# Kernel tuning notes

Hardware: AMD Instinct MI355X
Metric: run time of the kernel (lower is better)

The kernel has to match this reference:

```python
"""Hybrid parallel-branch diffusion backbone: DEPTH layers over latent tokens with a context prefix.

Inputs:
  x      (BATCH, SEQ, D_MODEL)      noisy latent tokens on a flattened grid (row = t // GRID_W, col = t % GRID_W)
  c      (BATCH, D_MODEL)           per-sample conditioning vector (timestep + pooled condition)
  ctx    (BATCH, CTX_LEN, D_MODEL)  context tokens (no grid, no position)
  c_ctx  (D_MODEL,)                 learned constant conditioning vector for context tokens
  per-layer parameters stacked along a leading DEPTH axis.
Output:
  (BATCH, SEQ, D_MODEL) latent stream after the final RMSNorm.

Each layer: adaLN-modulated RMSNorm -> one combined input projection whose columns feed four parallel
mixers (GQA attention with qk-RMSNorm and 2-D axial rotary, short gated conv, grouped 2-D Fourier
mixing, multi-scale centred pooling) plus four per-channel sigmoid branch gates -> per-branch
projections to D_MODEL -> gated sum -> one output projection -> adaLN gate + residual; then an
adaLN-modulated ConvFFN (gated MLP with centred depthwise width-3 conv) + residual. Context tokens go
through the same weights, modulated by c_ctx, and only read context; latent queries attend to latent
plus all context keys in one softmax.
"""
import jax, jax.numpy as jnp
from jax import lax

D_MODEL = 1024
BATCH = 8
SEQ = 2048
DEPTH = 2

CTX_LEN = 256
GRID_W = 64
NORM_EPS = 1e-6

N_HEADS = 8
N_KV_HEADS = 2
HEAD_DIM = 64
Q_GROUP = N_HEADS // N_KV_HEADS
Q_WIDTH = N_HEADS * HEAD_DIM
KV_WIDTH = N_KV_HEADS * HEAD_DIM
ROPE_THETA = 10000.0
AXIS_PAIRS = HEAD_DIM // 4
Q_BLOCK = 128

SC_WIDTH = 256
FOURIER_GROUPS = 4
FOURIER_WIDTH = 256
FOURIER_GROUP = FOURIER_WIDTH // FOURIER_GROUPS
POOL_WINDOWS = (2, 4, 8, 16)
POOL_WIDTH = 256
POOL_GROUP = POOL_WIDTH // len(POOL_WINDOWS)

N_BRANCHES = 4
D_FF = 2816

OFF_Q = 0
OFF_K = OFF_Q + Q_WIDTH
OFF_V = OFF_K + KV_WIDTH
OFF_SC = OFF_V + KV_WIDTH
OFF_F = OFF_SC + 3 * SC_WIDTH
OFF_P = OFF_F + FOURIER_WIDTH
OFF_G = OFF_P + POOL_WIDTH
IN_WIDTH = OFF_G + N_BRANCHES * D_MODEL


def rmsnorm(x, g):
    xf = x.astype(jnp.float32)
    y = xf * lax.rsqrt(jnp.mean(xf * xf, axis=-1, keepdims=True) + NORM_EPS)
    return (y * g.astype(jnp.float32)).astype(x.dtype)


def adaln(cvec, w_mod, b_mod):
    m = jax.nn.silu(cvec) @ w_mod + b_mod
    return m.reshape(cvec.shape[0], 6, D_MODEL)


def modulate(h, shift, scale):
    return h * (1.0 + scale[:, None, :]) + shift[:, None, :]


def dwconv3(x, w):
    xp = jnp.pad(x, ((0, 0), (1, 1), (0, 0)))
    return xp[:, :-2] * w[0] + xp[:, 1:-1] * w[1] + xp[:, 2:] * w[2]


def axial_rope(n):
    rows = n // GRID_W
    row = jnp.repeat(jnp.arange(rows), GRID_W).astype(jnp.float32)
    col = jnp.tile(jnp.arange(GRID_W), rows).astype(jnp.float32)
    inv = ROPE_THETA ** (-jnp.arange(AXIS_PAIRS, dtype=jnp.float32) / AXIS_PAIRS)
    ang = jnp.stack([row[:, None] * inv, col[:, None] * inv], axis=1)
    ang = ang[None, :, None, :, None, :]
    return jnp.cos(ang), jnp.sin(ang)


def apply_rope(x, cos, sin):
    b, n, h, _ = x.shape
    xr = x.astype(jnp.float32).reshape(b, n, h, 2, 2, AXIS_PAIRS)
    rot = jnp.concatenate([-xr[..., 1:2, :], xr[..., 0:1, :]], axis=-2)
    return (xr * cos + rot * sin).reshape(b, n, h, HEAD_DIM).astype(x.dtype)


def kv_heads(z_kv, k_gain):
    b, n, _ = z_kv.shape
    k = rmsnorm(z_kv[..., :KV_WIDTH].reshape(b, n, N_KV_HEADS, HEAD_DIM), k_gain)
    v = z_kv[..., KV_WIDTH:].reshape(b, n, N_KV_HEADS, HEAD_DIM)
    return k, v


def attend_blocked(q, k, v):
    b, n, _, _ = q.shape
    nb = n // Q_BLOCK
    qb = q.reshape(b, nb, Q_BLOCK, N_KV_HEADS, Q_GROUP, HEAD_DIM).transpose(1, 0, 2, 3, 4, 5)
    scale = HEAD_DIM ** -0.5

    def one_block(qq):
        s = jnp.einsum("bqkgd,bskd->bkgqs", qq, k).astype(jnp.float32) * scale
        p = jax.nn.softmax(s, axis=-1).astype(v.dtype)
        return jnp.einsum("bkgqs,bskd->bqkgd", p, v)

    o = lax.map(one_block, qb)
    return o.transpose(1, 0, 2, 3, 4, 5).reshape(b, n, Q_WIDTH)


def pool_minus_identity(x):
    _, n, _ = x.shape
    xf = x.astype(jnp.float32)
    cs = jnp.pad(jnp.cumsum(xf, axis=1), ((0, 0), (1, 0), (0, 0)))
    t = jnp.arange(n)
    outs = []
    for gi, w in enumerate(POOL_WINDOWS):
        left, right = (w - 1) // 2, w // 2
        lo = jnp.maximum(t - left, 0)
        hi = jnp.minimum(t + right + 1, n)
        sl = slice(gi * POOL_GROUP, (gi + 1) * POOL_GROUP)
        csg = cs[..., sl]
        cnt = (hi - lo).astype(jnp.float32)[None, :, None]
        mean = (jnp.take(csg, hi, axis=1) - jnp.take(csg, lo, axis=1)) / cnt
        outs.append(mean - xf[..., sl])
    return jnp.concatenate(outs, axis=-1).astype(x.dtype)


def token_mixers(z, k, v, q_gain, conv_sc, pool_mat, pool_scale,
                 w_br_attn, w_br_sc, w_br_f, w_br_p, w_out, rope, ctx_kv):
    b, n, _ = z.shape
    q = rmsnorm(z[..., OFF_Q:OFF_K].reshape(b, n, N_HEADS, HEAD_DIM), q_gain)
    if rope is not None:
        cos, sin = rope
        q = apply_rope(q, cos, sin)
        k = apply_rope(k, cos, sin)
    if ctx_kv is not None:
        k = jnp.concatenate([k, ctx_kv[0]], axis=1)
        v = jnp.concatenate([v, ctx_kv[1]], axis=1)
    o_attn = attend_blocked(q, k, v) @ w_br_attn
    zs = z[..., OFF_SC:OFF_F]
    gb, gc, xs = zs[..., :SC_WIDTH], zs[..., SC_WIDTH:2 * SC_WIDTH], zs[..., 2 * SC_WIDTH:]
    o_sc = (gb * dwconv3(gc * xs, conv_sc)) @ w_br_sc
    xg = z[..., OFF_F:OFF_P].astype(jnp.float32).reshape(b, n, FOURIER_GROUPS, FOURIER_GROUP)
    xfour = jnp.fft.fft2(xg, axes=(1, 3), norm="ortho").real.astype(z.dtype).reshape(b, n, FOURIER_WIDTH)
    o_f = xfour @ w_br_f
    pooled = pool_minus_identity(z[..., OFF_P:OFF_G]).reshape(b, n, len(POOL_WINDOWS), POOL_GROUP)
    yp = jnp.einsum("bngc,gcd->bngd", pooled, pool_mat).reshape(b, n, POOL_WIDTH) * pool_scale
    o_p = yp @ w_br_p
    g = jax.nn.sigmoid(z[..., OFF_G:].reshape(b, n, N_BRANCHES, D_MODEL))
    y = g[:, :, 0] * o_attn + g[:, :, 1] * o_sc + g[:, :, 2] * o_f + g[:, :, 3] * o_p
    return y @ w_out


def conv_ffn(h, w_up, conv_w, w_down):
    u = dwconv3(h @ w_up, conv_w)
    a, bval = u[..., :D_FF], u[..., D_FF:]
    return (jax.nn.silu(a) * bval) @ w_down


def setup_inputs(seed: int = 0) -> dict:
    key = jax.random.key(seed)
    ks = jax.random.split(key, 24)
    f32 = jnp.float32

    def nrm(k, shape, scale):
        return jax.random.normal(k, shape, f32) * scale

    L, D = DEPTH, D_MODEL
    return {
        "x": nrm(ks[0], (BATCH, SEQ, D), 1.0),
        "c": nrm(ks[1], (BATCH, D), 1.0),
        "ctx": nrm(ks[2], (BATCH, CTX_LEN, D), 1.0),
        "c_ctx": nrm(ks[3], (D,), 1.0),
        "w_mod": nrm(ks[4], (L, D, 6 * D), 0.5 * D ** -0.5),
        "b_mod": nrm(ks[5], (L, 6 * D), 0.02),
        "norm1": 1.0 + nrm(ks[6], (L, D), 0.02),
        "norm2": 1.0 + nrm(ks[7], (L, D), 0.02),
        "w_in": nrm(ks[8], (L, D, IN_WIDTH), D ** -0.5),
        "conv_sc": nrm(ks[9], (L, 3, SC_WIDTH), 3 ** -0.5),
        "qk_gain": 1.0 + nrm(ks[10], (L, 2, HEAD_DIM), 0.02),
        "pool_mat": nrm(ks[11], (L, len(POOL_WINDOWS), POOL_GROUP, POOL_GROUP), POOL_GROUP ** -0.5),
        "pool_scale": 1.0 + nrm(ks[12], (L, POOL_WIDTH), 0.02),
        "w_br_attn": nrm(ks[13], (L, Q_WIDTH, D), Q_WIDTH ** -0.5),
        "w_br_sc": nrm(ks[14], (L, SC_WIDTH, D), SC_WIDTH ** -0.5),
        "w_br_f": nrm(ks[15], (L, FOURIER_WIDTH, D), FOURIER_WIDTH ** -0.5),
        "w_br_p": nrm(ks[16], (L, POOL_WIDTH, D), POOL_WIDTH ** -0.5),
        "w_out": nrm(ks[17], (L, D, D), D ** -0.5),
        "w_up": nrm(ks[18], (L, D, 2 * D_FF), D ** -0.5),
        "w_conv_ffn": nrm(ks[19], (L, 3, 2 * D_FF), 3 ** -0.5),
        "w_down": nrm(ks[20], (L, D_FF, D), D_FF ** -0.5),
        "final_norm": 1.0 + nrm(ks[21], (D,), 0.02),
    }


def reference(x, c, ctx, c_ctx, w_mod, b_mod, norm1, norm2, w_in, conv_sc, qk_gain, pool_mat,
              pool_scale, w_br_attn, w_br_sc, w_br_f, w_br_p, w_out, w_up, w_conv_ffn, w_down, final_norm):
    rope = axial_rope(x.shape[1])
    lat, cx = x, ctx
    for l in range(DEPTH):
        m_lat = adaln(c, w_mod[l], b_mod[l])
        m_ctx = adaln(c_ctx[None], w_mod[l], b_mod[l])
        q_gain, k_gain = qk_gain[l, 0], qk_gain[l, 1]
        mixer_params = (q_gain, conv_sc[l], pool_mat[l], pool_scale[l],
                        w_br_attn[l], w_br_sc[l], w_br_f[l], w_br_p[l], w_out[l])
        last = l == DEPTH - 1

        hc = modulate(rmsnorm(cx, norm1[l]), m_ctx[:, 0], m_ctx[:, 1])
        if last:
            kc, vc = kv_heads(hc @ w_in[l][:, OFF_K:OFF_SC], k_gain)
        else:
            zc = hc @ w_in[l]
            kc, vc = kv_heads(zc[..., OFF_K:OFF_SC], k_gain)

        hl = modulate(rmsnorm(lat, norm1[l]), m_lat[:, 0], m_lat[:, 1])
        zl = hl @ w_in[l]
        kl, vl = kv_heads(zl[..., OFF_K:OFF_SC], k_gain)
        lat = lat + m_lat[:, 2][:, None, :] * token_mixers(zl, kl, vl, *mixer_params, rope, (kc, vc))
        hf = modulate(rmsnorm(lat, norm2[l]), m_lat[:, 3], m_lat[:, 4])
        lat = lat + m_lat[:, 5][:, None, :] * conv_ffn(hf, w_up[l], w_conv_ffn[l], w_down[l])

        if not last:
            cx = cx + m_ctx[:, 2][:, None, :] * token_mixers(zc, kc, vc, *mixer_params, None, None)
            hfc = modulate(rmsnorm(cx, norm2[l]), m_ctx[:, 3], m_ctx[:, 4])
            cx = cx + m_ctx[:, 5][:, None, :] * conv_ffn(hfc, w_up[l], w_conv_ffn[l], w_down[l])
    return rmsnorm(lat, final_norm)
```

## Files before the change

kernel.hip:

```cpp
#include <hip/hip_runtime.h>
#include <hip/hip_cooperative_groups.h>
#include <cstdio>
#include <cstdint>
namespace cg = cooperative_groups;

#define LAS __attribute__((address_space(3)))
#define DI __device__ __forceinline__
typedef unsigned short bf16_t;
typedef short bf16x8 __attribute__((ext_vector_type(8)));
typedef short s16x4 __attribute__((ext_vector_type(4)));
typedef float f32x4 __attribute__((ext_vector_type(4)));
typedef float f32x2_t __attribute__((ext_vector_type(2)));
typedef float f32x16 __attribute__((ext_vector_type(16)));
typedef unsigned u32x4 __attribute__((ext_vector_type(4)));
typedef unsigned u32x2 __attribute__((ext_vector_type(2)));
typedef __bf16 bf16x2_t __attribute__((ext_vector_type(2)));

constexpr int D = 1024, SEQ = 2048, NB = 8, CTXL = 256;
constexpr int ML = NB * SEQ;
constexpr int MC = NB * CTXL;
constexpr int MT = ML + MC;
constexpr int INW = 6144, DFF = 2816, UPW = 5632;
constexpr int NZ = 6400;
constexpr int SKV = SEQ + CTXL;
constexpr float EPS = 1e-6f;

constexpr size_t MiB = 1u << 20;
constexpr size_t WS_CTL = 0;
constexpr size_t WS_MODS = 64 * 1024;
constexpr size_t MODS_BYTES = 2 * 9 * 6144 * 4;
constexpr size_t WS_ROPE = 1 * MiB;
constexpr size_t WS_CX = 2 * MiB;
constexpr size_t WS_FML = 10 * MiB;
constexpr size_t WS_FMC = 26 * MiB;
constexpr size_t WS_WIN = 27 * MiB;
constexpr size_t WS_WBR = WS_WIN + (size_t)NZ * 1024 * 2;
constexpr size_t WS_WOUT = 42 * MiB;
constexpr size_t WS_H = 44 * MiB;
constexpr size_t WS_ACT4 = 44 * MiB;
constexpr size_t WS_ZQ = 89 * MiB;
constexpr size_t WS_ZS = 107 * MiB;
constexpr size_t WS_ZP = 134 * MiB;
constexpr size_t WS_KB = 143 * MiB;
constexpr size_t WS_VT = WS_KB + (size_t)NB * 2 * SKV * 64 * 2;
constexpr size_t WS_YTL = 152 * MiB;
constexpr size_t WS_YTC = 168 * MiB;
constexpr size_t WS_G8 = 170 * MiB;
constexpr size_t WS_PY = 134 * MiB;
constexpr size_t WS_Y = 89 * MiB;
constexpr size_t WS_ACT = 89 * MiB;
constexpr size_t WS_WUP = 226 * MiB;
constexpr size_t WS_WDN = 237 * MiB;
constexpr size_t WS_RAW = 243 * MiB;
constexpr size_t WS_END = 256 * MiB;
static_assert(WS_WBR + 1024 * 1280 * 2 <= WS_WOUT && WS_VT + (size_t)NB * 2 * SKV * 64 * 2 <= WS_YTL, "ws map");
static_assert(WS_G8 + (size_t)MT * 4096 <= WS_WDN + 6 * MiB && WS_RAW + 288ull * 4 * UPW * 2 <= WS_END, "ws map");
static_assert(WS_ACT + (size_t)MT * DFF * 2 <= WS_WUP, "ws map");

constexpr int LDS_BYTES = 131072 + 4096;
#define REP_P2 1
#define REP_DFT 1
#define REP_ATTN 1
#define REP_SCP 1
#define REP_P4 1
#define REP_P7 1
#define REP_NORM 1

DI unsigned cvtpk(float lo, float hi) { f32x2_t v = {lo, hi}; bf16x2_t b = __builtin_convertvector(v, bf16x2_t); return __builtin_bit_cast(unsigned, b); }
DI float bflo(unsigned u) { return __uint_as_float(u << 16); }
DI float bfhi(unsigned u) { return __uint_as_float(u & 0xffff0000u); }
DI float wave_sum(float v) {
#pragma unroll
    for (int o = 1; o < 64; o <<= 1) v += __shfl_xor(v, o);
    return v;
}
DI int tid_() { int t; asm volatile("v_mov_b32 %0, %1" : "=v"(t) : "v"((int)threadIdx.x)); return t; }
DI float sigmoidf_(float v) { return 1.0f / (1.0f + __expf(-v)); }

struct Params { const float* in[22]; float* out; unsigned char* ws; };
typedef const __attribute__((address_space(4))) Params* KP;
DI KP getp() { KP q = (KP)__builtin_amdgcn_kernarg_segment_ptr(); asm volatile("" : "+s"(q)); return q; }

namespace pg8 {
constexpr int BM = 256, BK = 64, HALF = 128, HTB = HALF * BK * 2, STAGE_BYTES = 8 * HTB, NXCD = 8, WGM = 8;
DI int lds_byte(int r, int c) { const int st = (r >> 4) * 2 + (c >> 5), rr = r & 15, cc = c & 31, ob = rr * 64 + cc * 2; return st * 1024 + (ob ^ (((ob >> 9) & 1) << 5)); }
DI void stage_rc(int b, int& R, int& C) { const int st = b / 1024, sb = b % 1024, swz = sb ^ (((sb >> 9) & 1) << 5); R = (st >> 1) * 16 + swz / 64; C = (st & 1) * 32 + (swz % 64) / 2; }
DI int perm32(int rho) { const int n = rho >> 4, i = rho & 15; return 8 * (i >> 2) + 4 * n + (i & 3); }

struct Unit { int pm, pn, koff, nt, tag; };
struct Gemm { const bf16_t* A; const bf16_t* Bt; int lda, ldb; };

struct Sched {
    int nM, nN, nwg, G, c, nx, xpm0, xpn, sub, nt;
    DI void init(int nM_, int nN_, int G_, int c_, int nt_) { nM = nM_; nN = nN_; nwg = nM * nN; G = G_; c = c_; nx = 0; xpm0 = 0; xpn = 0; sub = 1; nt = nt_; }
    DI bool next(int i, Unit& u) const {
        int ti = i, s = 0;
        if (sub == 4) { ti = i >> 2; s = i & 3; }
        const long L = (long)ti * G + c;
        if (L < nwg) {
            int wgid = (int)L; { const int q = nwg / NXCD, r = nwg % NXCD, xcd = wgid % NXCD, off = wgid / NXCD; wgid = (xcd < r ? xcd * (q + 1) : r * (q + 1) + (xcd - r) * q) + off; }
            const int nig = WGM * nN, gid = wgid / nig, fm = gid * WGM, gsz = (nM - fm) < WGM ? (nM - fm) : WGM;
            u.pm = fm + ((wgid % nig) % gsz); u.pn = (wgid % nig) / gsz;
        } else if (L - nwg < nx) { u.pm = xpm0 + (int)(L - nwg); u.pn = xpn; }
        else return false;
        if (sub == 4) { u.tag = s; u.koff = (s == 0) ? 0 : 256 + 256 * s; u.nt = (s == 0) ? 8 : 4; }
        else { u.tag = 0; u.koff = 0; u.nt = nt; }
        return true;
    }
};

typedef f32x4 Acc[2][2][4][2];
DI void zero_acc(Acc& acc) {
#pragma unroll
    for (int a = 0; a < 2; ++a)
#pragma unroll
        for (int b = 0; b < 2; ++b)
#pragma unroll
            for (int m = 0; m < 4; ++m)
#pragma unroll
                for (int n = 0; n < 2; ++n) acc[a][b][m][n] = (f32x4){0.f, 0.f, 0.f, 0.f};
}

template <class Epi, bool ALIGN_EPI>
DI void gemm_phase(LAS unsigned char* lds, const Gemm g, const Sched& S, const Epi& E) {
    int tid; asm volatile("v_mov_b32 %0, %1" : "=v"(tid) : "v"((int)threadIdx.x));
    const int wid = __builtin_amdgcn_readfirstlane(tid >> 6), lane = tid & 63, wr = wid >> 2, wc = wid & 3, fr = lane & 15, fq = lane >> 4;
    unsigned voffA[2], voffB[2];
#pragma unroll
    for (int i = 0; i < 2; ++i) { int R, C; stage_rc(tid * 16 + i * 8192, R, C); const int Rb = Epi::PERM ? ((R & ~31) + perm32(R & 31)) : R;
        voffA[i] = (unsigned)(R * g.lda + C) * 2u; voffB[i] = (unsigned)(Rb * g.ldb + C) * 2u; }
    const size_t kstep = (size_t)(BK * 2);
    const size_t hstepA = (size_t)HALF * g.lda * 2, hstepB = (size_t)HALF * g.ldb * 2;
    const size_t tstepA = 2 * hstepA, tstepB = 2 * hstepB;
    const unsigned ldsw = (unsigned)wid * 1024u;
    const int aoff = lds_byte(wr * 64 + fr, fq * 8), boff = lds_byte(wc * 32 + fr, fq * 8);
#define PG8_SA(b, h) (((b) * 2 + (h)) * HTB)
// ... 14 lines not shown
    { int l2; asm volatile("v_mov_b32 %0, %1" : "=v"(l2) : "v"(lane)); E.init(acc, cur, wr, wc, l2 & 15, l2 >> 4); }
    PG8_WAIT_V(0);
    bf16x8 At[4][2], B0[2][2], B1[2][2];
    const char* cA = (const char*)g.A + (size_t)cur.pm * tstepA + (size_t)cur.koff * 2; const char* cB = (const char*)g.Bt + (size_t)cur.pn * tstepB + (size_t)cur.koff * 2;
    PG8_STAGE(PG8_SB(0, 0), cB, voffB); PG8_STAGE(PG8_SB(0, 1), cB + hstepB, voffB); PG8_STAGE(PG8_SA(0, 0), cA, voffA); PG8_STAGE(PG8_SA(0, 1), cA + hstepA, voffA);
    if (wr == 1) PG8_BAR;
    PG8_WAIT_V(2); PG8_BAR;
    PG8_STAGE(PG8_SB(1, 0), cB + kstep, voffB); PG8_STAGE(PG8_SA(1, 0), cA + kstep, voffA); PG8_STAGE(PG8_SB(1, 1), cB + hstepB + kstep, voffB);
    PG8_WAIT_V(6); PG8_BAR;
    for (;;) {
        const bool has_next = S.next(ui + 1, nxt);
        const char* nA = has_next ? (const char*)g.A + (size_t)nxt.pm * tstepA + (size_t)nxt.koff * 2 : cA;
        const char* nB = has_next ? (const char*)g.Bt + (size_t)nxt.pn * tstepB + (size_t)nxt.koff * 2 : cB;
        const int nt = cur.nt;
        for (int t = 0; t < nt; t += 2) {
            const bool last = (t == nt - 2);
            const char* a1 = cA + (size_t)(t + 1) * kstep;
            const char* a2 = last ? nA : cA + (size_t)(t + 2) * kstep; const char* b2 = last ? nB : cB + (size_t)(t + 2) * kstep;
            const char* a3 = a2 + kstep; const char* b3 = b2 + kstep;
            PG8_LDB(B0, 0, 0); PG8_LDB(B1, 0, 1); PG8_SCHED; PG8_LDA(At, 0, 0); PG8_STAGE(PG8_SA(1, 1), a1 + hstepA, voffA);
            PG8_WAIT_V(8); PG8_WAIT_L(0); PG8_BAR; PG8_MMA(0, 0, At, B0); PG8_MMA(0, 1, At, B1); PG8_BAR; PG8_SCHED;
            PG8_LDA(At, 0, 1); PG8_STAGE(PG8_SB(0, 0), b2, voffB); PG8_STAGE(PG8_SB(0, 1), b2 + hstepB, voffB); PG8_STAGE(PG8_SA(0, 0), a2, voffA);
            PG8_WAIT_V(8); PG8_WAIT_L(0); PG8_BAR; PG8_MMA(1, 0, At, B0); PG8_MMA(1, 1, At, B1); PG8_BAR; PG8_SCHED;
            PG8_LDB(B0, 1, 0); PG8_LDB(B1, 1, 1); PG8_SCHED; PG8_LDA(At, 1, 0); PG8_STAGE(PG8_SA(0, 1), a2 + hstepA, voffA);
            PG8_WAIT_V(8); PG8_WAIT_L(0); PG8_BAR; PG8_MMA(0, 0, At, B0); PG8_MMA(0, 1, At, B1); PG8_BAR; PG8_SCHED;
            PG8_LDA(At, 1, 1); PG8_STAGE(PG8_SB(1, 0), b3, voffB); PG8_STAGE(PG8_SB(1, 1), b3 + hstepB, voffB); PG8_STAGE(PG8_SA(1, 0), a3, voffA);
            PG8_WAIT_V(8); PG8_WAIT_L(0); PG8_BAR; PG8_MMA(1, 0, At, B0); PG8_MMA(1, 1, At, B1); PG8_BAR; PG8_SCHED;
        }
        if constexpr (ALIGN_EPI) { if (wr == 0) PG8_BAR; }
        int l2; asm volatile("v_mov_b32 %0, %1" : "=v"(l2) : "v"(lane));
        E(acc, cur, wr, wc, l2 & 15, l2 >> 4);
        if (!has_next) break;
        E.init(acc, nxt, wr, wc, l2 & 15, l2 >> 4);
        PG8_WAIT_V(0);
        cur = nxt; cA = nA; cB = nB; ++ui;
        if constexpr (ALIGN_EPI) { if (wr == 1) PG8_BAR; }
    }
    PG8_WAIT_V(0);
    if constexpr (!ALIGN_EPI) { if (wr == 0) PG8_BAR; }
    PG8_BAR;
#undef PG8_SA
#undef PG8_SB
#undef PG8_STAGE
#undef PG8_LDA
#undef PG8_LDB
#undef PG8_MMA
#undef PG8_WAIT_V
#undef PG8_WAIT_L
#undef PG8_BAR
#undef PG8_SCHED
}
}
using pg8::Acc; using pg8::Unit;

struct EpiZ {
    static constexpr bool PERM = false;
    bf16_t *ZQ, *ZS, *ZP, *KB, *VT, *YTL, *YTC; unsigned char* G8;
    const float *ropec, *ropes, *qg, *kg;
    DI void init(Acc& acc, const Unit&, int, int, int, int) const { pg8::zero_acc(acc); }
    DI void operator()(Acc& acc, const Unit& u, int wr, int wc, int fr, int fq) const {
        const bool isctx = u.pm >= 64;
        const int pn = u.pn;
        if (pn <= 2) {
            if (pn == 2 && wc >= 2) {
                const int g = wc - 2;
#pragma unroll
                for (int ai = 0; ai < 2; ++ai)
// ... 116 lines not shown
        const unsigned yo = (unsigned)(fr * 1024 + 8 * fq);
#pragma unroll
        for (int ai = 0; ai < 2; ++ai) {
            u32x2 gw[4][2];
#pragma unroll
            for (int m = 0; m < 4; ++m)
#pragma unroll
                for (int bj = 0; bj < 2; ++bj) gw[m][bj] = *(const u32x2*)(ub + ((ai * 128 + m * 16) * 4096 + bj * 128) + lo);
#pragma unroll
            for (int m = 0; m < 4; ++m)
#pragma unroll
                for (int bj = 0; bj < 2; ++bj) {
                    f32x4 v[2];
#pragma unroll
                    for (int n = 0; n < 2; ++n) { const unsigned w = n ? gw[m][bj].y : gw[m][bj].x;
#pragma unroll
                        for (int x = 0; x < 4; ++x) { const float gq = ((float)((w >> (8 * x)) & 255u) + 0.5f) * (1.0f / 256.0f); v[n][x] = acc[ai][bj][m][n][x] * gq; } }
                    unsigned char* pp = pyb + (size_t)(((ai * 4 + m) * 2 + bj) * 512) * 16;
                    if (u.tag != 0) {
                        const u32x4 pv = *(const u32x4*)pp;
                        v[0][0] += bflo(pv.x); v[0][1] += bfhi(pv.x); v[0][2] += bflo(pv.y); v[0][3] += bfhi(pv.y);
                        v[1][0] += bflo(pv.z); v[1][1] += bfhi(pv.z); v[1][2] += bflo(pv.w); v[1][3] += bfhi(pv.w);
                    }
                    u32x4 w; w.x = cvtpk(v[0][0], v[0][1]); w.y = cvtpk(v[0][2], v[0][3]); w.z = cvtpk(v[1][0], v[1][1]); w.w = cvtpk(v[1][2], v[1][3]);
                    if (u.tag != 3) *(u32x4*)pp = w;
                    else *(u32x4*)(yb + ((ai * 128 + m * 16) * 1024 + bj * 128) + yo) = w;
                }
        }
    }
};

struct EpiRes {
    static constexpr bool PERM = false;
    const float* srcL; float* dstL; const float* srcC; float* dstC; const float* gates;
    DI void init(Acc& acc, const Unit&, int, int, int, int) const { pg8::zero_acc(acc); }
    DI void operator()(Acc& acc, const Unit& u, int wr, int wc, int fr, int fq) const {
        const bool isctx = u.pm >= 64;
        const size_t rb = isctx ? ((size_t)(u.pm - 64) * 256 + wr * 64) : ((size_t)u.pm * 256 + wr * 64);
        const float* sb = (isctx ? srcC : srcL) + rb * D + u.pn * 256 + 32 * wc;
        float* db = (isctx ? dstC : dstL) + rb * D + u.pn * 256 + 32 * wc;
        const float* gb = gates + (size_t)(isctx ? 8 : (u.pm >> 3)) * 6144 + u.pn * 256 + 32 * wc;
        const unsigned lo = (unsigned)(fr * D + 4 * fq), go = (unsigned)(4 * fq);
#pragma unroll
        for (int ai = 0; ai < 2; ++ai)
#pragma unroll
            for (int m = 0; m < 4; ++m) {
#pragma unroll
                for (int bj = 0; bj < 2; ++bj)
#pragma unroll
                    for (int n = 0; n < 2; ++n) {
                        const int co = (ai * 128 + m * 16) * D + bj * 128 + n * 16;
                        const f32x4 s = *(const f32x4*)(sb + co + lo), gg = *(const f32x4*)(gb + (bj * 128 + n * 16) + go);
                        *(f32x4*)(db + co + lo) = s + gg * acc[ai][bj][m][n];
                    }
                if (m == 3) asm volatile("" ::: "memory");
            }
    }
};

struct EpiUp {
    static constexpr bool PERM = true;
    bf16_t* ACT; bf16_t* RAW; const float* wconv;
    DI void init(Acc& acc, const Unit&, int, int, int, int) const { pg8::zero_acc(acc); }
    DI void operator()(Acc& acc, const Unit& u, int wr, int wc, int fr, int fq) const {
        const int lane = fr + 16 * fq;
        const int jl = 32 * wc + 8 * fq;
        const int ja = u.pn * 128 + jl;
        bf16_t* ab = ACT + ((size_t)u.pm * 256 + wr * 64) * DFF + u.pn * 128 + 32 * wc;
        const unsigned alo = (unsigned)(fr * DFF + 8 * fq);
#pragma unroll
        for (int ai = 0; ai < 2; ++ai) {
            const int rbase = u.pm * 256 + ai * 128 + wr * 64;
#pragma unroll
            for (int m = 0; m < 4; m += 3) {
                const bool dump = (m == 0) ? (fr < 2) : (fr >= 14);
// ... 96 lines not shown
        const LAS float* tb = tab + cs * 64;
        float a = 0.f;
#pragma unroll 4
        for (int c4 = 0; c4 < 16; ++c4) { const f32x4 v = *(const f32x4*)(src + 4 * c4);
#pragma unroll
            for (int x = 0; x < 4; ++x) a += v[x] * tb[(k2 * (4 * c4 + x)) & 63]; }
        WinT[(size_t)(1536 + nrow) * 1024 + k] = (bf16_t)(cvtpk(a * 0.125f, 0.f) & 0xffff);
    }
    const float* pm = q->in[11] + (size_t)l * 4 * 64 * 64; const float* psc = q->in[12] + (size_t)l * 256; const float* wp = q->in[16] + (size_t)l * 256 * D;
    for (int e = gt; e < 256 * 1024; e += NGT) {
        const int n = e & 1023, gc = e >> 10, g = gc >> 6;
        float a = 0.f;
#pragma unroll 8
        for (int d = 0; d < 64; ++d) a += pm[(size_t)gc * 64 + d] * psc[g * 64 + d] * wp[(size_t)(g * 64 + d) * D + n];
        WbrT[(size_t)n * 1280 + 1024 + gc] = (bf16_t)(cvtpk(a, 0.f) & 0xffff);
    }
    __syncthreads();
}

DI void conv_ffn(int l, LAS unsigned char* lds, int G) {
    KP q = getp(); unsigned char* ws = q->ws;
    const int tid = tid_(), lane = tid & 63, wave = tid >> 6;
    const int gw = blockIdx.x * 8 + wave, NGW = G * 8;
    LAS float* scr = (LAS float*)(lds + wave * 8448);
    bf16_t* WupT = (bf16_t*)(ws + WS_WUP); bf16_t* WdnT = (bf16_t*)(ws + WS_WDN);
    constexpr int I_U = 16 * 176, I_D = 44 * 32;
    for (int it = gw; it < I_U + I_D; it += NGW) {
        int r = it;
        if (r < I_U) { const int kb = r / 176, nb = r % 176, n0 = nb * 32; transpose_item(q->in[18] + (size_t)l * D * UPW, UPW, kb * 64, n0, WupT, wup_dest(n0), 1024, 0, scr, lane); continue; } r -= I_U;
        { const int kb = r / 32, nb = r % 32; transpose_item(q->in[20] + (size_t)l * DFF * D, D, kb * 64, nb * 32, WdnT, nb * 32, DFF, 0, scr, lane); }
    }
}

DI void norm_rows2(const float* x0, const float* x1, const float* gain, const float* md0, const float* md1, int si, bf16_t* o0, bf16_t* o1, int lane) {
    const f32x4* xr0 = (const f32x4*)x0 + lane; const f32x4* xr1 = (const f32x4*)x1 + lane;
    f32x4 v0[4], v1[4]; float s0 = 0.f, s1 = 0.f;
#pragma unroll
    for (int j = 0; j < 4; ++j) { v0[j] = xr0[64 * j]; v1[j] = xr1[64 * j]; }
#pragma unroll
    for (int j = 0; j < 4; ++j) { s0 += (v0[j][0] * v0[j][0] + v0[j][1] * v0[j][1]) + (v0[j][2] * v0[j][2] + v0[j][3] * v0[j][3]); s1 += (v1[j][0] * v1[j][0] + v1[j][1] * v1[j][1]) + (v1[j][2] * v1[j][2] + v1[j][3] * v1[j][3]); }
    const float r0 = rsqrtf(wave_sum(s0) * (1.0f / D) + EPS), r1 = rsqrtf(wave_sum(s1) * (1.0f / D) + EPS);
#pragma unroll
    for (int j = 0; j < 4; ++j) {
        const int c = 256 * j + 4 * lane;
        const f32x4 g = *(const f32x4*)(gain + c);
        const f32x4 sh0 = *(const f32x4*)(md0 + si * 1024 + c), sc0 = *(const f32x4*)(md0 + (si + 1) * 1024 + c);
        const f32x4 sh1 = *(const f32x4*)(md1 + si * 1024 + c), sc1 = *(const f32x4*)(md1 + (si + 1) * 1024 + c);
        const f32x4 h0 = ((v0[j] * r0) * g) * (1.0f + sc0) + sh0, h1 = ((v1[j] * r1) * g) * (1.0f + sc1) + sh1;
        u32x2 w0; w0.x = cvtpk(h0[0], h0[1]); w0.y = cvtpk(h0[2], h0[3]);
        u32x2 w1; w1.x = cvtpk(h1[0], h1[1]); w1.y = cvtpk(h1[2], h1[3]);
        *(u32x2*)(o0 + c) = w0; *(u32x2*)(o1 + c) = w1;
    }
}
DI void norm_phase(const float* srcL, const float* srcC, bool do_ctx, const float* gain, const float* mods, int si, bf16_t* H, int G) {
    const int tid = tid_(), lane = tid & 63, wave = tid >> 6;
    const int gw = blockIdx.x * 8 + wave, NGW = G * 8;
    const int nrows = do_ctx ? MT : ML;
    for (int r = 2 * gw; r < nrows; r += 2 * NGW) {
        const float *x0, *x1, *md0, *md1;
        if (r < ML) { x0 = srcL + (size_t)r * D; md0 = mods + (size_t)(r >> 11) * 6144; x1 = x0 + D; md1 = md0; }
        else { x0 = srcC + (size_t)(r - ML) * D; md0 = mods + (size_t)8 * 6144; x1 = x0 + D; md1 = md0; }
        norm_rows2(x0, x1, gain, md0, md1, si, H + (size_t)r * D, H + (size_t)(r + 1) * D, lane);
    }
}

DI void attn_qk(f32x16& p0, f32x16& p1, const LAS unsigned char* kl, const bf16x8 (&qf)[4], int r32, int h) {
    constexpr int PITCH = 144;
#pragma unroll
    for (int i = 0; i < 16; ++i) { p0[i] = 0.f; p1[i] = 0.f; }
#pragma unroll
    for (int s = 0; s < 4; ++s) {
        const bf16x8 ka = *(const LAS bf16x8*)(kl + r32 * PITCH + (16 * s + 8 * h) * 2);
        const bf16x8 kb2 = *(const LAS bf16x8*)(kl + (32 + r32) * PITCH + (16 * s + 8 * h) * 2);
        p0 = __builtin_amdgcn_mfma_f32_32x32x16_bf16(ka, qf[s], p0, 0, 0, 0);
        p1 = __builtin_amdgcn_mfma_f32_32x32x16_bf16(kb2, qf[s], p1, 0, 0, 0);
    }
}
#define ATTN_ITER(FAST, t, PC0, PC1, PN0, PN1, KW, VW, KL, VL) do { \
        const int cur = (t) & 1; \
        if ((t) + 3 < nkt) KL = *(const u32x4*)(kbase + ((size_t)((t) + 3) * 64 + srow) * 64 + sch * 8); \
        if ((t) + 2 < nkt) VL = *(const u32x4*)(vbase + (size_t)srow * SKV + ((t) + 2) * 64 + sch * 8); \
        if ((t) + 1 < nkt) attn_qk(PN0, PN1, lds + (cur ^ 1) * TB, qf, r32, h); \
        if (FAST) {                                           \
            f32x2_t rs = {0.f, 0.f}; \
            _Pragma("unroll") for (int i = 0; i < 16; i += 2) { \
                f32x2_t a0, a1; \
                a0.x = __builtin_amdgcn_exp2f(PC0[i]); a0.y = __builtin_amdgcn_exp2f(PC0[i + 1]); a1.x = __builtin_amdgcn_exp2f(PC1[i]); a1.y = __builtin_amdgcn_exp2f(PC1[i + 1]); \
                PC0[i] = a0.x; PC0[i + 1] = a0.y; PC1[i] = a1.x; PC1[i + 1] = a1.y; rs += a0 + a1; } \
            l_run += rs.x + rs.y; \
        } else { \
        float mx0 = fmaxf(PC0[0], PC1[0]), mx1 = fmaxf(PC0[1], PC1[1]); \
        _Pragma("unroll") for (int i = 2; i < 16; i += 2) { mx0 = fmaxf(mx0, fmaxf(PC0[i], PC1[i])); mx1 = fmaxf(mx1, fmaxf(PC0[i + 1], PC1[i + 1])); } \
        float mx = fmaxf(mx0, mx1); \
        mx = fmaxf(mx, __shfl_xor(mx, 32)); \
        const float m_new = fmaxf(m_run, mx); \
// ... 235 lines not shown
        const float bm = (kc == 0) ? b_mod[l * INW + j] : 0.f;
#pragma unroll
        for (int v = 0; v < 9; ++v) atomicAdd(&MODS[(size_t)(l * 9 + v) * INW + j], a[v] + bm);
    }
    for (int e = gt; e < 2048 * 32; e += NGT) {
        const int t = e >> 5, ax = (e >> 4) & 1, i = e & 15;
        const float pos = (float)(ax ? (t & 63) : (t >> 6));
        const float inv = powf(10000.0f, -(float)i * (1.0f / 16.0f));
        float sn, cs; sincosf(pos * inv, &sn, &cs);
        ROPEC[e] = cs; ROPES[e] = sn;
    }
    for (int e = gt; e < 2048 * 512; e += NGT) {
        const int k1 = e >> 9, c8 = e & 511, part = c8 >> 8, n0 = (c8 & 255) * 8;
        float v[8];
#pragma unroll
        for (int j = 0; j < 8; ++j) { const int mm = (k1 * (n0 + j)) & 2047; float sn, cs; sincospif((float)mm * (1.0f / 1024.0f), &sn, &cs); v[j] = (part ? -sn : cs) * 0.022097086912079608f; }
        u32x4 w; w.x = cvtpk(v[0], v[1]); w.y = cvtpk(v[2], v[3]); w.z = cvtpk(v[4], v[5]); w.w = cvtpk(v[6], v[7]);
        *(u32x4*)(FML + (size_t)k1 * 4096 + part * 2048 + n0) = w;
    }
    for (int e = gt; e < 256 * 64; e += NGT) {
        const int k1 = e >> 6, c8 = e & 63, part = c8 >> 5, n0 = (c8 & 31) * 8;
        float v[8];
#pragma unroll
        for (int j = 0; j < 8; ++j) { const int mm = (k1 * (n0 + j)) & 255; float sn, cs; sincospif((float)mm * (1.0f / 128.0f), &sn, &cs); v[j] = (part ? -sn : cs) * 0.0625f; }
        u32x4 w; w.x = cvtpk(v[0], v[1]); w.y = cvtpk(v[2], v[3]); w.z = cvtpk(v[4], v[5]); w.w = cvtpk(v[6], v[7]);
        *(u32x4*)(FMC + (size_t)k1 * 512 + part * 256 + n0) = w;
    }
}
DI void ph_norm(int l, int which, bool do_ctx) {
    KP q = getp(); unsigned char* ws = q->ws;
    const float* MODS = (const float*)(ws + WS_MODS);
    const float* srcL = (l == 0 && which == 0) ? q->in[0] : (const float*)q->out;
    const float* srcC = (l == 0 && which == 0) ? q->in[2] : (const float*)(ws + WS_CX);
    norm_phase(srcL, srcC, do_ctx, q->in[which ? 7 : 6] + l * D, MODS + (size_t)l * 9 * INW, which ? 3 : 0, (bf16_t*)(ws + WS_H), gridDim.x);
}
DI void ph2(int l, LAS unsigned char* lds) {
    KP q = getp(); unsigned char* ws = q->ws;
    const int G = gridDim.x, cu = blockIdx.x;
    pg8::Gemm g{(const bf16_t*)(ws + WS_H), (const bf16_t*)(ws + WS_WIN), 1024, 1024};
    pg8::Sched S;
    if (l == 0) S.init(72, 25, G, cu, 16);
    else { S.init(64, 25, G, cu, 16); S.nx = 8; S.xpm0 = 64; S.xpn = 2; }
    float* ROPEC = (float*)(ws + WS_ROPE);
    EpiZ E{(bf16_t*)(ws + WS_ZQ), (bf16_t*)(ws + WS_ZS), (bf16_t*)(ws + WS_ZP), (bf16_t*)(ws + WS_KB), (bf16_t*)(ws + WS_VT), (bf16_t*)(ws + WS_YTL), (bf16_t*)(ws + WS_YTC), ws + WS_G8,
           ROPEC, ROPEC + 2048 * 32, q->in[10] + l * 128, q->in[10] + l * 128 + 64};
    pg8::gemm_phase<EpiZ, true>(lds, g, S, E);
}
DI void ph3_dft(int l, LAS unsigned char* lds) {
    KP q = getp(); unsigned char* ws = q->ws;
    const int G = gridDim.x, cu = blockIdx.x;
    const int nsub = (l == 0) ? 2 : 1;
#pragma nounroll
    for (int j = 0; j < nsub; ++j) {
        pg8::Gemm g; pg8::Sched S; EpiDft E;
        if (j == 0) { g = pg8::Gemm{(const bf16_t*)(ws + WS_FML), (const bf16_t*)(ws + WS_YTL), 4096, 4096}; S.init(8, 8, G, cu, 64); E = EpiDft{(bf16_t*)(ws + WS_ACT4), 0, SEQ}; }
        else { g = pg8::Gemm{(const bf16_t*)(ws + WS_FMC), (const bf16_t*)(ws + WS_YTC), 512, 512}; S.init(1, 8, G, (cu + G - 64) % G, 8); E = EpiDft{(bf16_t*)(ws + WS_ACT4), ML, CTXL}; }
        pg8::gemm_phase<EpiDft, true>(lds, g, S, E);
    }
}
DI void ph3_attn(int l, LAS unsigned char* lds) {
    KP q = getp(); unsigned char* ws = q->ws;
    const int G = gridDim.x, cu = blockIdx.x;
    const bf16_t* ZQ = (const bf16_t*)(ws + WS_ZQ); const bf16_t* KB = (const bf16_t*)(ws + WS_KB); const bf16_t* VT = (const bf16_t*)(ws + WS_VT); bf16_t* ACT4 = (bf16_t*)(ws + WS_ACT4);
    bool fast;
    {
        const int ln = tid_() & 63;
        float gq = fabsf(q->in[10][l * 128 + ln]), gk = fabsf(q->in[10][l * 128 + 64 + ln]);
// ... 6 lines not shown
        if (cu >= 64) {
            const int x = cu & 7, idx = (cu - 64) >> 3;
#pragma nounroll
            for (int u = idx; u < 64; u += 24) { const int a = (2 * x + (u >> 5)) * 32 + (u & 31); attn_unit(lds, ZQ, KB, VT, ACT4, a >> 6, (a >> 5) & 1, (a >> 6) * SEQ + (a & 31) * 64, 0, 36, fast); }
        }
    } else {
#pragma nounroll
        for (int a = cu; a < 512; a += G) attn_unit(lds, ZQ, KB, VT, ACT4, a >> 6, (a >> 5) & 1, (a >> 6) * SEQ + (a & 31) * 64, 0, 36, fast);
    }
    if (l == 0) {
#pragma nounroll
        for (int a = (cu + 64) % G; a < 64; a += G) attn_unit(lds, ZQ, KB, VT, ACT4, a >> 3, (a >> 2) & 1, ML + (a >> 3) * CTXL + (a & 3) * 64, SEQ, 4, fast);
    }
}
DI void ph3_scpool(int l) {
    KP q = getp(); unsigned char* ws = q->ws;
    scpool_phase((const bf16_t*)(ws + WS_ZS), (const bf16_t*)(ws + WS_ZP), (bf16_t*)(ws + WS_ACT4), q->in[9] + l * 768, l == 0 ? MT : ML, gridDim.x);
}
DI void ph4(int l, LAS unsigned char* lds) {
    KP q = getp(); unsigned char* ws = q->ws;
    const int G = gridDim.x, cu = blockIdx.x;
    pg8::Gemm g{(const bf16_t*)(ws + WS_ACT4), (const bf16_t*)(ws + WS_WBR), 1280, 1280};
    pg8::Sched S; S.init(l == 0 ? 72 : 64, 4, G, cu, 8); S.sub = 4;
    EpiBr E{ws + WS_G8, (bf16_t*)(ws + WS_Y), ws + WS_PY + (size_t)cu * 131072};
    pg8::gemm_phase<EpiBr, true>(lds, g, S, E);
}
DI void ph_res(int l, int which, LAS unsigned char* lds) {
    KP q = getp(); unsigned char* ws = q->ws;
    const int G = gridDim.x, cu = blockIdx.x;
    const float* mods = (const float*)(ws + WS_MODS) + (size_t)l * 9 * INW;
    float* OUT = q->out; float* CX = (float*)(ws + WS_CX);
    pg8::Gemm g; pg8::Sched S; EpiRes E;
    if (which == 0) {
        g = pg8::Gemm{(const bf16_t*)(ws + WS_Y), (const bf16_t*)(ws + WS_WOUT), 1024, 1024}; S.init(l == 0 ? 72 : 64, 4, G, cu, 16);
        E = EpiRes{(l == 0) ? q->in[0] : (const float*)OUT, OUT, (l == 0) ? q->in[2] : (const float*)CX, CX, mods + 2 * 1024};
    } else {
        g = pg8::Gemm{(const bf16_t*)(ws + WS_ACT), (const bf16_t*)(ws + WS_WDN), DFF, DFF}; S.init(l == 0 ? 72 : 64, 4, G, cu, 44);
        E = EpiRes{OUT, OUT, CX, CX, mods + 5 * 1024};
    }
    pg8::gemm_phase<EpiRes, true>(lds, g, S, E);
}
DI void ph7(int l, LAS unsigned char* lds) {
    KP q = getp(); unsigned char* ws = q->ws;
    const int G = gridDim.x, cu = blockIdx.x;
    pg8::Gemm g{(const bf16_t*)(ws + WS_H), (const bf16_t*)(ws + WS_WUP), 1024, 1024};
    pg8::Sched S; S.init(l == 0 ? 72 : 64, 22, G, cu, 16);
    EpiUp E{(bf16_t*)(ws + WS_ACT), (bf16_t*)(ws + WS_RAW), q->in[19] + (size_t)l * 3 * UPW};
    pg8::gemm_phase<EpiUp, true>(lds, g, S, E);
}
DI void ph7b(int l) {
    KP q = getp(); unsigned char* ws = q->ws;
    fixup_phase((const bf16_t*)(ws + WS_RAW), (bf16_t*)(ws + WS_ACT), q->in[19] + (size_t)l * 3 * UPW, l == 0 ? 288 : 256, gridDim.x);
}
DI void ph_final() {
    KP q = getp();
    const int tid = tid_(), lane = tid & 63, gw = blockIdx.x * 8 + (tid >> 6), NGW = gridDim.x * 8;
    const float* fg = q->in[21]; float* OUT = q->out;
    for (int r = gw; r < ML; r += NGW) {
        f32x4* xr = (f32x4*)(OUT + (size_t)r * D) + lane;
        f32x4 v[4]; float s = 0.f;
#pragma unroll
        for (int j = 0; j < 4; ++j) { v[j] = xr[64 * j]; s += (v[j][0] * v[j][0] + v[j][1] * v[j][1]) + (v[j][2] * v[j][2] + v[j][3] * v[j][3]); }
        const float rstd = rsqrtf(wave_sum(s) * (1.0f / D) + EPS);
#pragma unroll
        for (int j = 0; j < 4; ++j) { const f32x4 gg = *(const f32x4*)(fg + 256 * j + 4 * lane); xr[64 * j] = (v[j] * rstd) * gg; }
    }
}

__global__ void __launch_bounds__(512, 2) mega(Params p) {
    extern __shared__ __attribute__((aligned(16))) unsigned char lds_raw[];
    LAS unsigned char* lds = (LAS unsigned char*)lds_raw;
    cg::grid_group grid = cg::this_grid();
    volatile LAS unsigned* xst = (volatile LAS unsigned*)(lds + 131072 + 64);
    if (threadIdx.x < 2) xst[threadIdx.x] = 0u;
    __syncthreads();
    { KP q = getp(); xb_post((unsigned*)(q->ws + WS_CTL)); }
#define GBAR() do { KP q_ = getp(); xcd_barrier((unsigned*)(q_->ws + WS_CTL), xst); } while (0)
    ph0(lds);
    grid.sync();
    ph_norm(0, 0, true);
    conv_mixer(0, lds, gridDim.x);
    GBAR();
#pragma nounroll
    for (int l = 0; l < 2; ++l) {
        for (int rep = 0; rep < REP_P2; ++rep) ph2(l, lds);
        GBAR();
        for (int rep = 0; rep < REP_DFT; ++rep) ph3_dft(l, lds);
        for (int rep = 0; rep < REP_ATTN; ++rep) ph3_attn(l, lds);
        for (int rep = 0; rep < REP_SCP; ++rep) ph3_scpool(l);
        GBAR();
        for (int rep = 0; rep < REP_P4; ++rep) ph4(l, lds);
        GBAR();
        ph_res(l, 0, lds);
        GBAR();
        for (int rep = 0; rep < REP_NORM; ++rep) ph_norm(l, 1, l == 0);
        conv_ffn(l, lds, gridDim.x);
        if (l == 0) conv_mixer(1, lds, gridDim.x);
        GBAR();
        for (int rep = 0; rep < REP_P7; ++rep) ph7(l, lds);
        GBAR();
        ph7b(l);
        GBAR();
        ph_res(l, 1, lds);
        GBAR();
        if (l == 0) { ph_norm(1, 0, true); GBAR(); }
        else ph_final();
    }
#undef GBAR
}

extern "C" void kernel_launch(void* const* d_in, const int* in_sizes, int n_in, void* d_out, int out_size, void* d_ws, size_t ws_size, hipStream_t stream) {
    static int grid_blocks = 0;
    if (grid_blocks == 0) {
        if (n_in != 22 || ws_size < WS_END) { fprintf(stderr, "kernel_launch: unexpected inputs (n_in %d, ws %zu)\n", n_in, ws_size); grid_blocks = -1; return; }
// ... 19 lines not shown
```

Before: 2.377 ms.

## Split-K context residual GEMM tiles into partial buffers and reduce in norm phase

For layer 0, the context rows of the output-projection and down-projection residual GEMMs are split along K into four sub-units each, which improves load balance across the grid. The first split applies the residual in place, while the other three write gated partial sums to a new workspace buffer. The following norm phase adds those partials back into the context stream and writes it out. The change also drops a vmem wait between GEMM units and moves conv_mixer(0) before the first grid sync. In exchange it adds extra global traffic for the partial buffers and relies on correct ordering of the removed wait.

```diff
diff --git a/kernel.hip b/kernel.hip
--- a/kernel.hip
+++ b/kernel.hip
@@ -49,6 +49,7 @@
 constexpr size_t WS_PY = 134 * MiB;
 constexpr size_t WS_Y = 89 * MiB;
 constexpr size_t WS_ACT = 89 * MiB;
+constexpr size_t WS_CXP = 190 * MiB;
 constexpr size_t WS_WUP = 226 * MiB;
 constexpr size_t WS_WDN = 237 * MiB;
 constexpr size_t WS_RAW = 243 * MiB;
@@ -91,8 +92,8 @@
 struct Gemm { const bf16_t* A; const bf16_t* Bt; int lda, ldb; };
 
 struct Sched {
-    int nM, nN, nwg, G, c, nx, xpm0, xpn, sub, nt;
-    DI void init(int nM_, int nN_, int G_, int c_, int nt_) { nM = nM_; nN = nN_; nwg = nM * nN; G = G_; c = c_; nx = 0; xpm0 = 0; xpn = 0; sub = 1; nt = nt_; }
+    int nM, nN, nwg, G, c, nx, xpm0, xpn, sub, nt, xs;
+    DI void init(int nM_, int nN_, int G_, int c_, int nt_) { nM = nM_; nN = nN_; nwg = nM * nN; G = G_; c = c_; nx = 0; xpm0 = 0; xpn = 0; sub = 1; nt = nt_; xs = 0; }
     DI bool next(int i, Unit& u) const {
         int ti = i, s = 0;
         if (sub == 4) { ti = i >> 2; s = i & 3; }
@@ -101,7 +102,15 @@
             int wgid = (int)L; { const int q = nwg / NXCD, r = nwg % NXCD, xcd = wgid % NXCD, off = wgid / NXCD; wgid = (xcd < r ? xcd * (q + 1) : r * (q + 1) + (xcd - r) * q) + off; }
             const int nig = WGM * nN, gid = wgid / nig, fm = gid * WGM, gsz = (nM - fm) < WGM ? (nM - fm) : WGM;
             u.pm = fm + ((wgid % nig) % gsz); u.pn = (wgid % nig) / gsz;
-        } else if (L - nwg < nx) { u.pm = xpm0 + (int)(L - nwg); u.pn = xpn; }
+        } else if (L - nwg < nx) {
+            const int j = (int)(L - nwg);
+            if (xs > 0) {
+                const int tile = j >> 2, ks = j & 3; u.pm = 64 + (tile >> 2); u.pn = tile & 3; u.tag = 1 + ks;
+                if (xs == 1) { u.koff = ks * 256; u.nt = 4; } else { u.koff = (ks == 0 ? 0 : ks == 1 ? 12 : ks == 2 ? 24 : 34) * 64; u.nt = ks < 2 ? 12 : 10; }
+                return true;
+            }
+            u.pm = xpm0 + j; u.pn = xpn;
+        }
         else return false;
         if (sub == 4) { u.tag = s; u.koff = (s == 0) ? 0 : 256 + 256 * s; u.nt = (s == 0) ? 8 : 4; }
         else { u.tag = 0; u.koff = 0; u.nt = nt; }
@@ -182,7 +191,6 @@
         E(acc, cur, wr, wc, l2 & 15, l2 >> 4);
         if (!has_next) break;
         E.init(acc, nxt, wr, wc, l2 & 15, l2 >> 4);
-        PG8_WAIT_V(0);
         cur = nxt; cA = nA; cB = nB; ++ui;
         if constexpr (ALIGN_EPI) { if (wr == 1) PG8_BAR; }
     }
@@ -365,7 +373,7 @@
 
 struct EpiRes {
     static constexpr bool PERM = false;
-    const float* srcL; float* dstL; const float* srcC; float* dstC; const float* gates;
+    const float* srcL; float* dstL; const float* srcC; float* dstC; const float* gates; float* cxp;
     DI void init(Acc& acc, const Unit&, int, int, int, int) const { pg8::zero_acc(acc); }
     DI void operator()(Acc& acc, const Unit& u, int wr, int wc, int fr, int fq) const {
         const bool isctx = u.pm >= 64;
@@ -374,6 +382,22 @@
         float* db = (isctx ? dstC : dstL) + rb * D + u.pn * 256 + 32 * wc;
         const float* gb = gates + (size_t)(isctx ? 8 : (u.pm >> 3)) * 6144 + u.pn * 256 + 32 * wc;
         const unsigned lo = (unsigned)(fr * D + 4 * fq), go = (unsigned)(4 * fq);
+        if (u.tag >= 2) {
+            float* pb = cxp + (size_t)(u.tag - 2) * MC * D + rb * D + u.pn * 256 + 32 * wc;
+#pragma unroll
+            for (int ai = 0; ai < 2; ++ai)
+#pragma unroll
+                for (int m = 0; m < 4; ++m)
+#pragma unroll
+                    for (int bj = 0; bj < 2; ++bj)
+#pragma unroll
+                        for (int n = 0; n < 2; ++n) {
+                            const int co = (ai * 128 + m * 16) * D + bj * 128 + n * 16;
+                            const f32x4 gg = *(const f32x4*)(gb + (bj * 128 + n * 16) + go);
+                            *(f32x4*)(pb + co + lo) = gg * acc[ai][bj][m][n];
+                        }
+            return;
+        }
 #pragma unroll
         for (int ai = 0; ai < 2; ++ai)
 #pragma unroll
@@ -536,11 +560,20 @@
     }
 }
 
-DI void norm_rows2(const float* x0, const float* x1, const float* gain, const float* md0, const float* md1, int si, bf16_t* o0, bf16_t* o1, int lane) {
+DI void norm_rows2(const float* x0, const float* x1, const float* gain, const float* md0, const float* md1, int si, bf16_t* o0, bf16_t* o1, int lane, const float* part, float* wb) {
     const f32x4* xr0 = (const f32x4*)x0 + lane; const f32x4* xr1 = (const f32x4*)x1 + lane;
     f32x4 v0[4], v1[4]; float s0 = 0.f, s1 = 0.f;
 #pragma unroll
     for (int j = 0; j < 4; ++j) { v0[j] = xr0[64 * j]; v1[j] = xr1[64 * j]; }
+    if (part) {
+#pragma unroll
+        for (int pi = 0; pi < 3; ++pi) { const f32x4* p0 = (const f32x4*)(part + (size_t)pi * MC * D) + lane;
+#pragma unroll
+            for (int j = 0; j < 4; ++j) { v0[j] += p0[64 * j]; v1[j] += p0[256 + 64 * j]; } }
+        f32x4* w0 = (f32x4*)wb + lane;
+#pragma unroll
+        for (int j = 0; j < 4; ++j) { w0[64 * j] = v0[j]; w0[256 + 64 * j] = v1[j]; }
+    }
 #pragma unroll
     for (int j = 0; j < 4; ++j) { s0 += (v0[j][0] * v0[j][0] + v0[j][1] * v0[j][1]) + (v0[j][2] * v0[j][2] + v0[j][3] * v0[j][3]); s1 += (v1[j][0] * v1[j][0] + v1[j][1] * v1[j][1]) + (v1[j][2] * v1[j][2] + v1[j][3] * v1[j][3]); }
     const float r0 = rsqrtf(wave_sum(s0) * (1.0f / D) + EPS), r1 = rsqrtf(wave_sum(s1) * (1.0f / D) + EPS);
@@ -556,7 +589,7 @@
         *(u32x2*)(o0 + c) = w0; *(u32x2*)(o1 + c) = w1;
     }
 }
-DI void norm_phase(const float* srcL, const float* srcC, bool do_ctx, const float* gain, const float* mods, int si, bf16_t* H, int G) {
+DI void norm_phase(const float* srcL, const float* srcC, bool do_ctx, const float* gain, const float* mods, int si, bf16_t* H, int G, const float* cxp, float* cxw) {
     const int tid = tid_(), lane = tid & 63, wave = tid >> 6;
     const int gw = blockIdx.x * 8 + wave, NGW = G * 8;
     const int nrows = do_ctx ? MT : ML;
@@ -564,7 +597,8 @@
         const float *x0, *x1, *md0, *md1;
         if (r < ML) { x0 = srcL + (size_t)r * D; md0 = mods + (size_t)(r >> 11) * 6144; x1 = x0 + D; md1 = md0; }
         else { x0 = srcC + (size_t)(r - ML) * D; md0 = mods + (size_t)8 * 6144; x1 = x0 + D; md1 = md0; }
-        norm_rows2(x0, x1, gain, md0, md1, si, H + (size_t)r * D, H + (size_t)(r + 1) * D, lane);
+        const bool pc = (r >= ML) && cxp;
+        norm_rows2(x0, x1, gain, md0, md1, si, H + (size_t)r * D, H + (size_t)(r + 1) * D, lane, pc ? cxp + (size_t)(r - ML) * D : nullptr, pc ? cxw + (size_t)(r - ML) * D : nullptr);
     }
 }
 
@@ -866,7 +900,8 @@
     const float* MODS = (const float*)(ws + WS_MODS);
     const float* srcL = (l == 0 && which == 0) ? q->in[0] : (const float*)q->out;
     const float* srcC = (l == 0 && which == 0) ? q->in[2] : (const float*)(ws + WS_CX);
-    norm_phase(srcL, srcC, do_ctx, q->in[which ? 7 : 6] + l * D, MODS + (size_t)l * 9 * INW, which ? 3 : 0, (bf16_t*)(ws + WS_H), gridDim.x);
+    const bool parts = !(l == 0 && which == 0);
+    norm_phase(srcL, srcC, do_ctx, q->in[which ? 7 : 6] + l * D, MODS + (size_t)l * 9 * INW, which ? 3 : 0, (bf16_t*)(ws + WS_H), gridDim.x, parts ? (const float*)(ws + WS_CXP) : nullptr, (float*)(ws + WS_CX));
 }
 DI void ph2(int l, LAS unsigned char* lds) {
     KP q = getp(); unsigned char* ws = q->ws;
@@ -939,11 +974,13 @@
     float* OUT = q->out; float* CX = (float*)(ws + WS_CX);
     pg8::Gemm g; pg8::Sched S; EpiRes E;
     if (which == 0) {
-        g = pg8::Gemm{(const bf16_t*)(ws + WS_Y), (const bf16_t*)(ws + WS_WOUT), 1024, 1024}; S.init(l == 0 ? 72 : 64, 4, G, cu, 16);
-        E = EpiRes{(l == 0) ? q->in[0] : (const float*)OUT, OUT, (l == 0) ? q->in[2] : (const float*)CX, CX, mods + 2 * 1024};
+        g = pg8::Gemm{(const bf16_t*)(ws + WS_Y), (const bf16_t*)(ws + WS_WOUT), 1024, 1024}; S.init(64, 4, G, cu, 16);
+        if (l == 0) { S.xs = 1; S.nx = 128; }
+        E = EpiRes{(l == 0) ? q->in[0] : (const float*)OUT, OUT, (l == 0) ? q->in[2] : (const float*)CX, CX, mods + 2 * 1024, (float*)(ws + WS_CXP)};
     } else {
-        g = pg8::Gemm{(const bf16_t*)(ws + WS_ACT), (const bf16_t*)(ws + WS_WDN), DFF, DFF}; S.init(l == 0 ? 72 : 64, 4, G, cu, 44);
-        E = EpiRes{OUT, OUT, CX, CX, mods + 5 * 1024};
+        g = pg8::Gemm{(const bf16_t*)(ws + WS_ACT), (const bf16_t*)(ws + WS_WDN), DFF, DFF}; S.init(64, 4, G, cu, 44);
+        if (l == 0) { S.xs = 2; S.nx = 128; }
+        E = EpiRes{OUT, OUT, CX, CX, mods + 5 * 1024, (float*)(ws + WS_CXP)};
     }
     pg8::gemm_phase<EpiRes, true>(lds, g, S, E);
 }
@@ -984,9 +1021,9 @@
     { KP q = getp(); xb_post((unsigned*)(q->ws + WS_CTL)); }
 #define GBAR() do { KP q_ = getp(); xcd_barrier((unsigned*)(q_->ws + WS_CTL), xst); } while (0)
     ph0(lds);
+    conv_mixer(0, lds, gridDim.x);
     grid.sync();
     ph_norm(0, 0, true);
-    conv_mixer(0, lds, gridDim.x);
     GBAR();
 #pragma nounroll
     for (int l = 0; l < 2; ++l) {
```

Result: no change. 2.368 ms (-0.4%).
